# Performance work log

Hardware: AMD Instinct MI355X
Metric: run time of the kernel (lower is better)

The kernel has to match this reference:

```python
import math
import jax, jax.numpy as jnp
from jax import lax

D_MODEL = 1024
BATCH = 16
SEQ = 256
DEPTH = 2
DEC_BATCH = 4
DEC_SEQ = 2048
PAST_LEN = 256

GRID_W = 64
HEAD_DIM = 64
GQA_Q_HEADS = 8
GQA_KV_HEADS = 2
MLA_HEADS = 8
MLA_Q_RANK = 384
MLA_KV_RANK = 256
MLA_NOPE = 64
MLA_ROPE = 32
MLA_V = 64
HY_CH = 512
HY_ORDER = 2
HY_BANDS = 8
HY_EMB = 1 + 2 * HY_BANDS
HY_FFN = 64
HY_TARGET = 1e-2
HY_FAST_DECAY_PCT = 0.3
HY_SLOW_DECAY_PCT = 1.5
N_BRANCH = 3
BRANCH_W = 512
FFN_DIM = 2816
ROPE_THETA = 10000.0
Q_BLOCK = 128
EPS = 1e-6
MOD_CHUNKS = 6
SPLIT_SIZES = (GQA_Q_HEADS * HEAD_DIM, GQA_KV_HEADS * HEAD_DIM, GQA_KV_HEADS * HEAD_DIM,
               MLA_Q_RANK, MLA_KV_RANK, MLA_ROPE, 3 * HY_CH, N_BRANCH * D_MODEL)
IN_COLS = sum(SPLIT_SIZES)


def _split_points():
    pts, acc = [], 0
    for s in SPLIT_SIZES[:-1]:
        acc += s
        pts.append(acc)
    return pts


def rms_norm(x, g):
    xf = x.astype(jnp.float32)
    y = xf * lax.rsqrt(jnp.mean(xf * xf, axis=-1, keepdims=True) + EPS)
    return (y * g.astype(jnp.float32)).astype(x.dtype)


def grid_rope(L, rot_dim):
    rows = L // GRID_W
    row = jnp.repeat(jnp.arange(rows, dtype=jnp.float32), GRID_W)
    col = jnp.tile(jnp.arange(GRID_W, dtype=jnp.float32), rows)
    axis_dim = rot_dim // 2
    inv = ROPE_THETA ** (-jnp.arange(0, axis_dim, 2, dtype=jnp.float32) / axis_dim)
    ang = jnp.concatenate([row[:, None] * inv, col[:, None] * inv], axis=-1)
    return jnp.cos(ang), jnp.sin(ang)


def apply_rope(x, rope):
    cos, sin = rope
    shp = x.shape
    xr = x.astype(jnp.float32).reshape(shp[:-1] + (shp[-1] // 2, 2))
    x0, x1 = xr[..., 0], xr[..., 1]
    c = cos[:, None, :]
    s = sin[:, None, :]
    out = jnp.stack([x0 * c - x1 * s, x0 * s + x1 * c], axis=-1).reshape(shp)
    return out.astype(x.dtype)


def blocked_attention(q, k, v, scale):
    B, Lq, H, Dk = q.shape
    Hkv = k.shape[2]
    G = H // Hkv
    Dv = v.shape[-1]
    nb = Lq // Q_BLOCK
    qb = jnp.moveaxis(q.reshape(B, nb, Q_BLOCK, Hkv, G, Dk), 1, 0)

    def one_block(qblk):
        s = jnp.einsum("bqhgd,bkhd->bhgqk", qblk, k, preferred_element_type=jnp.float32) * scale
        p = jax.nn.softmax(s, axis=-1).astype(v.dtype)
        return jnp.einsum("bhgqk,bkhd->bqhgd", p, v)

    o = lax.map(one_block, qb)
    return jnp.moveaxis(o, 0, 1).reshape(B, Lq, H, Dv)


def dwconv3(x, w, b):
    xp = jnp.pad(x, ((0, 0), (1, 1), (0, 0)))
    return xp[:, :-2] * w[0] + xp[:, 1:-1] * w[1] + xp[:, 2:] * w[2] + b


def hyena_filters(L, w1, b1, w2, b2, w3, freq):
    f32 = jnp.float32
    t = jnp.arange(L, dtype=f32)
    tn = t / max(L - 1, 1)
    bands = jnp.linspace(1e-4, HY_BANDS - 1, HY_BANDS, dtype=f32)
    ang = (2.0 * math.pi / L) * t[:, None] * bands[None, :]
    z = jnp.concatenate([tn[:, None], jnp.cos(ang), -jnp.sin(ang)], axis=-1)
    freq = freq.astype(f32)
    h = jnp.sin(freq[0] * (z @ w1.astype(f32) + b1.astype(f32)))
    h = jnp.sin(freq[1] * (h @ w2.astype(f32) + b2.astype(f32)))
    h = (h @ w3.astype(f32)).reshape(L, 2, HY_ORDER, HY_CH)
    min_decay = math.log(HY_TARGET) / HY_FAST_DECAY_PCT
    max_decay = math.log(HY_TARGET) / HY_SLOW_DECAY_PCT
    deltas = jnp.abs(jnp.linspace(min_decay, max_decay, HY_CH, dtype=f32))
    window = jnp.exp(-tn[:, None] * deltas[None, :])
    h = h * window[:, None, None, :]
    fwd = h[:, 0]
    bwd = h[1:, 1]
    l1 = jnp.sum(jnp.abs(fwd), axis=0) + jnp.sum(jnp.abs(bwd), axis=0) + EPS
    fwd = fwd / l1
    bwd = bwd / l1
    kern = jnp.concatenate([fwd, jnp.zeros((1, HY_ORDER, HY_CH), f32), bwd[::-1]], axis=0)
    return jnp.fft.rfft(kern, axis=0)


def long_conv(u, kf):
    L = u.shape[1]
    uf = jnp.fft.rfft(u.astype(jnp.float32), n=2 * L, axis=1)
    return jnp.fft.irfft(uf * kf[None], n=2 * L, axis=1)[:, :L].astype(u.dtype)


def hyena_branch(hy_in, lp):
    L = hy_in.shape[1]
    u = dwconv3(hy_in, lp["hy_short_w"], lp["hy_short_b"])
    v, x1, x2 = jnp.split(u, 3, axis=-1)
    kf = hyena_filters(L, lp["hy_w1"], lp["hy_b1"], lp["hy_w2"], lp["hy_b2"], lp["hy_w3"], lp["hy_freq"])
    z = v
    for n, gate in enumerate((x1, x2)):
        z = gate * (long_conv(z, kf[:, n]) + lp["hy_bias"][n] * z)
    return z


def token_mixers(h, lp, ctx_cache, rope_a, rope_b):
    B, L, _ = h.shape
    proj = h @ lp["w_in"]
    q_a, k_a, v_a, cq, ckv, kpe, hy_in, gates = jnp.split(proj, _split_points(), axis=-1)
    q_a = rms_norm(q_a.reshape(B, L, GQA_Q_HEADS, HEAD_DIM), lp["gqa_q_norm"])
    k_a = rms_norm(k_a.reshape(B, L, GQA_KV_HEADS, HEAD_DIM), lp["gqa_k_norm"])
    v_a = v_a.reshape(B, L, GQA_KV_HEADS, HEAD_DIM)
    cq = rms_norm(cq, lp["mla_q_norm"])
    q_b = (cq @ lp["mla_w_uq"]).reshape(B, L, MLA_HEADS, MLA_NOPE + MLA_ROPE)
    q_nope, q_pe = q_b[..., :MLA_NOPE], q_b[..., MLA_NOPE:]
    ckv = rms_norm(ckv, lp["mla_kv_norm"])
    kpe = kpe[:, :, None, :]
    if ctx_cache is None:
        new_ctx = (k_a, v_a, ckv, kpe[:, :, 0])
        keys_a, vals_a, ckv_all, kpe_all = k_a, v_a, ckv, kpe
    else:
        new_ctx = None
        q_a = apply_rope(q_a, rope_a)
        q_pe = apply_rope(q_pe, rope_b)
        c_k, c_v, c_ckv, c_kpe = ctx_cache
        keys_a = jnp.concatenate([c_k, apply_rope(k_a, rope_a)], axis=1)
        vals_a = jnp.concatenate([c_v, v_a], axis=1)
        ckv_all = jnp.concatenate([c_ckv, ckv], axis=1)
        kpe_all = jnp.concatenate([c_kpe[:, :, None, :], apply_rope(kpe, rope_b)], axis=1)
    o_a = blocked_attention(q_a, keys_a, vals_a, HEAD_DIM ** -0.5).reshape(B, L, BRANCH_W)
    kv = (ckv_all @ lp["mla_w_ukv"]).reshape(B, -1, MLA_HEADS, MLA_NOPE + MLA_V)
    k_b = jnp.concatenate([kv[..., :MLA_NOPE], jnp.broadcast_to(kpe_all, kv.shape[:-1] + (MLA_ROPE,))], axis=-1)
    q_b = jnp.concatenate([q_nope, q_pe], axis=-1)
    o_b = blocked_attention(q_b, k_b, kv[..., MLA_NOPE:], (MLA_NOPE + MLA_ROPE) ** -0.5).reshape(B, L, BRANCH_W)
    o_c = hyena_branch(hy_in, lp)
    branches = jnp.einsum("nblc,ncd->nbld", jnp.stack([o_a, o_b, o_c]), lp["w_branch"])
    g = jax.nn.sigmoid(gates.reshape(B, L, N_BRANCH, D_MODEL))
    merged = jnp.einsum("blnd,nbld->bld", g, branches)
    return merged @ lp["w_out"], new_ctx


def conv_ffn(h, lp):
    u = dwconv3(h @ lp["ffn_up"], lp["ffn_conv_w"], lp["ffn_conv_b"])
    a, g = jnp.split(u, 2, axis=-1)
    return (jax.nn.silu(g) * a) @ lp["ffn_down"]


def trunk_layer(x, cond, lp, ctx_cache, rope_a, rope_b):
    mod = (jax.nn.silu(cond) @ lp["w_mod"] + lp["b_mod"])[:, None, :]
    sh1, sc1, g1, sh2, sc2, g2 = jnp.split(mod, MOD_CHUNKS, axis=-1)
    h = rms_norm(x, lp["norm1"]) * (1 + sc1) + sh1
    o, new_ctx = token_mixers(h, lp, ctx_cache, rope_a, rope_b)
    x = x + g1 * o
    h = rms_norm(x, lp["norm2"]) * (1 + sc2) + sh2
    x = x + g2 * conv_ffn(h, lp)
    return x, new_ctx


def setup_inputs(seed: int = 0) -> dict:
    key = jax.random.key(seed)
    keys = iter(jax.random.split(key, 48))
    f32 = jnp.float32
    D = D_MODEL

    def nrm(shape, scale):
        return jax.random.normal(next(keys), shape, f32) * scale

    def gain(shape):
        return 1.0 + nrm(shape, 0.05)

    return {
        "x_prompt": nrm((BATCH, SEQ, D), 1.0),
        "x_sample": nrm((DEC_BATCH, DEC_SEQ, D), 1.0),
        "cache_gqa_k": nrm((DEC_BATCH, DEPTH, PAST_LEN, GQA_KV_HEADS, HEAD_DIM), 1.0),
        "cache_gqa_v": nrm((DEC_BATCH, DEPTH, PAST_LEN, GQA_KV_HEADS, HEAD_DIM), 1.0),
        "cache_mla_ckv": nrm((DEC_BATCH, DEPTH, PAST_LEN, MLA_KV_RANK), 1.0),
        "cache_mla_kpe": nrm((DEC_BATCH, DEPTH, PAST_LEN, MLA_ROPE), 1.0),
        "c": nrm((DEC_BATCH, D), 1.0),
        "c_ctx": nrm((D,), 1.0),
        "w_mod": nrm((DEPTH, D, MOD_CHUNKS * D), 0.5 * D ** -0.5),
        "b_mod": nrm((DEPTH, MOD_CHUNKS * D), 0.01),
        "norm1": gain((DEPTH, D)),
        "norm2": gain((DEPTH, D)),
        "w_in": nrm((DEPTH, D, IN_COLS), D ** -0.5),
        "gqa_q_norm": gain((DEPTH, HEAD_DIM)),
        "gqa_k_norm": gain((DEPTH, HEAD_DIM)),
        "mla_q_norm": gain((DEPTH, MLA_Q_RANK)),
        "mla_kv_norm": gain((DEPTH, MLA_KV_RANK)),
        "mla_w_uq": nrm((DEPTH, MLA_Q_RANK, MLA_HEADS * (MLA_NOPE + MLA_ROPE)), MLA_Q_RANK ** -0.5),
        "mla_w_ukv": nrm((DEPTH, MLA_KV_RANK, MLA_HEADS * (MLA_NOPE + MLA_V)), MLA_KV_RANK ** -0.5),
        "hy_short_w": nrm((DEPTH, 3, 3 * HY_CH), 3 ** -0.5),
        "hy_short_b": nrm((DEPTH, 3 * HY_CH), 0.02),
        "hy_w1": nrm((DEPTH, HY_EMB, HY_FFN), HY_EMB ** -0.5),
        "hy_b1": nrm((DEPTH, HY_FFN), 0.1),
        "hy_w2": nrm((DEPTH, HY_FFN, HY_FFN), HY_FFN ** -0.5),
        "hy_b2": nrm((DEPTH, HY_FFN), 0.1),
        "hy_w3": nrm((DEPTH, HY_FFN, 2 * HY_ORDER * HY_CH), HY_FFN ** -0.5),
        "hy_freq": gain((DEPTH, 2, HY_FFN)),
        "hy_bias": nrm((DEPTH, HY_ORDER, HY_CH), 0.5),
        "w_branch": nrm((DEPTH, N_BRANCH, BRANCH_W, D), BRANCH_W ** -0.5),
        "w_out": nrm((DEPTH, D, D), D ** -0.5),
        "ffn_up": nrm((DEPTH, D, 2 * FFN_DIM), D ** -0.5),
        "ffn_conv_w": nrm((DEPTH, 3, 2 * FFN_DIM), 3 ** -0.5),
        "ffn_conv_b": nrm((DEPTH, 2 * FFN_DIM), 0.02),
        "ffn_down": nrm((DEPTH, FFN_DIM, D), FFN_DIM ** -0.5),
        "final_norm": gain((D,)),
    }


def reference(x_prompt, x_sample, cache_gqa_k, cache_gqa_v, cache_mla_ckv, cache_mla_kpe, c, c_ctx,
              w_mod, b_mod, norm1, norm2, w_in, gqa_q_norm, gqa_k_norm, mla_q_norm, mla_kv_norm,
              mla_w_uq, mla_w_ukv, hy_short_w, hy_short_b, hy_w1, hy_b1, hy_w2, hy_b2, hy_w3, hy_freq,
              hy_bias, w_branch, w_out, ffn_up, ffn_conv_w, ffn_conv_b, ffn_down, final_norm):
    L_lat = x_sample.shape[1]
    rope_a = grid_rope(L_lat, HEAD_DIM)
    rope_b = grid_rope(L_lat, MLA_ROPE)
    xp = x_prompt
# ... rest of the reference not shown
```

## Files before the change

kernel.hip:

```cpp
#include <hip/hip_runtime.h>
#include <hip/hip_cooperative_groups.h>
#include <cstdio>
#include <cstdint>
namespace cg = cooperative_groups;
namespace pg8 {
#define PG8_LAS __attribute__((address_space(3)))
typedef unsigned short bf16_t;
typedef short bf16x8 __attribute__((ext_vector_type(8)));
typedef float f32x4 __attribute__((ext_vector_type(4)));
typedef unsigned u32x4 __attribute__((ext_vector_type(4)));
constexpr int BM = 256, BK = 64, HALF = 128, HTB = HALF * BK * 2  , STAGE_BYTES = 8 * HTB, NXCD = 8, WGM = 8;

__host__ __device__ __forceinline__ int lds_byte(int r, int c) { const int st = (r >> 4) * 2 + (c >> 5), rr = r & 15, cc = c & 31, ob = rr * 64 + cc * 2; return st * 1024 + (ob ^ (((ob >> 9) & 1) << 5)); }
__host__ __device__ __forceinline__ void stage_rc(int b, int& R, int& C) { const int st = b / 1024, sb = b % 1024, swz = sb ^ (((sb >> 9) & 1) << 5); R = (st >> 1) * 16 + swz / 64; C = (st & 1) * 32 + (swz % 64) / 2; }
__host__ __device__ __forceinline__ int perm32(int rho) { const int n = rho >> 4, i = rho & 15; return 8 * (i >> 2) + 4 * n + (i & 3); }

struct Unit { int pm, pn, gi; };
struct Gemm { const bf16_t* A; const bf16_t* Bt; int M, N, K, lda, ldb; size_t gsA, gsB; };

struct StaticOrder {
    int nM, nN, nwg, G, c;
    __host__ __device__ void init(int M, int N, int G_, int c_) { nM = M / BM; nN = N / BM; nwg = nM * nN; G = G_; c = c_; }
    __host__ __device__ bool next(int i, Unit& u) const {
        const long L = (long)i * G + c; if (L >= nwg) return false;
        int wgid = (int)L; { const int q = nwg / NXCD, r = nwg % NXCD, xcd = wgid % NXCD, off = wgid / NXCD; wgid = (xcd < r ? xcd * (q + 1) : r * (q + 1) + (xcd - r) * q) + off; }
        const int nig = WGM * nN, gid = wgid / nig, fm = gid * WGM, gsz = (nM - fm) < WGM ? (nM - fm) : WGM;
        u.pm = fm + ((wgid % nig) % gsz); u.pn = (wgid % nig) / gsz; u.gi = 0; return true;
    }
    __device__ __forceinline__ void a_ready(const Unit&) const {}
    __device__ __forceinline__ void done(const Unit&) const {}
};
template <int NB> struct BatchOrder : StaticOrder {
    __host__ __device__ bool next(int i, Unit& u) const { if (i >= NB) return false; if (!StaticOrder::next(0, u)) return false; u.gi = i; return true; }
};


#ifndef GAS
#define GAS __attribute__((address_space(1)))
#endif
typedef float f32x2v __attribute__((ext_vector_type(2)));
typedef __bf16 bf16x2v __attribute__((ext_vector_type(2)));
__device__ __forceinline__ unsigned cvt_pk_bf16(float lo, float hi) { const f32x2v v = {lo, hi}; const bf16x2v b = __builtin_convertvector(v, bf16x2v); return __builtin_bit_cast(unsigned, b); }
__device__ __forceinline__ float sigm(float x) { return __builtin_amdgcn_rcpf(1.f + __expf(-x)); }
#define EPI_FOR _Pragma("unroll") for (int ai = 0; ai < 2; ++ai) _Pragma("unroll") for (int m = 0; m < 4; ++m) _Pragma("unroll") for (int bj = 0; bj < 2; ++bj)

template <int ACT  > struct EpiStore {
    static constexpr bool PERM = true, AFTER_DRAIN = false;
    bf16_t* O; int ld;
    __device__ __forceinline__ void operator()(const f32x4 (&acc)[2][2][4][2], const Unit& u, int wr, int wc, int fr, int fq) const {
        const int row0 = u.pm * BM + wr * 64 + fr, col0 = u.pn * BM + wc * 32 + 8 * fq;
        EPI_FOR { f32x4 v0 = acc[ai][bj][m][0], v1 = acc[ai][bj][m][1];
            if (ACT == 1) { v0 = (f32x4){sigm(v0[0]), sigm(v0[1]), sigm(v0[2]), sigm(v0[3])}; v1 = (f32x4){sigm(v1[0]), sigm(v1[1]), sigm(v1[2]), sigm(v1[3])}; }
            u32x4 w; w.x = cvt_pk_bf16(v0[0], v0[1]); w.y = cvt_pk_bf16(v0[2], v0[3]); w.z = cvt_pk_bf16(v1[0], v1[1]); w.w = cvt_pk_bf16(v1[2], v1[3]);
            *(GAS u32x4*)(O + (size_t)(row0 + ai * HALF + m * 16) * ld + col0 + bj * HALF) = w; }
    }
};
struct EpiSeg {
    static constexpr bool PERM = true, AFTER_DRAIN = false;
    bf16_t *QA, *KV, *CQ, *CKV, *HY;
    __device__ __forceinline__ void operator()(const f32x4 (&acc)[2][2][4][2], const Unit& u, int wr, int wc, int fr, int fq) const {
        bf16_t* base; int ld, coff; const int pn = u.pn;
        if (pn < 2) { base = QA; ld = 512; coff = 256 * pn; } else if (pn == 2) { base = KV; ld = 256; coff = 0; } else if (pn < 5) { base = CQ; ld = 512; coff = 256 * (pn - 3); }
        else if (pn == 5) { base = CKV; ld = 256; coff = 0; } else { base = HY; ld = 1536; coff = 256 * (pn - 6); }
        const int row0 = u.pm * BM + wr * 64 + fr, col0 = coff + wc * 32 + 8 * fq;
        EPI_FOR { const f32x4 v0 = acc[ai][bj][m][0], v1 = acc[ai][bj][m][1];
            u32x4 w; w.x = cvt_pk_bf16(v0[0], v0[1]); w.y = cvt_pk_bf16(v0[2], v0[3]); w.z = cvt_pk_bf16(v1[0], v1[1]); w.w = cvt_pk_bf16(v1[2], v1[3]);
            *(GAS u32x4*)(base + (size_t)(row0 + ai * HALF + m * 16) * ld + col0 + bj * HALF) = w; }
    }
};
struct EpiGate {
    static constexpr bool PERM = true, AFTER_DRAIN = false;
    bf16_t* S0;
    __device__ __forceinline__ void operator()(const f32x4 (&acc)[2][2][4][2], const Unit& u, int wr, int wc, int fr, int fq) const {
        const int n = u.pn >> 2; bf16_t* base = (bf16_t*)((unsigned char*)S0 + (size_t)n * (72u << 20) - (size_t)(n >> 1) * (48u << 20));
        const int row0 = u.pm * BM + wr * 64 + fr, col0 = (u.pn & 3) * BM + wc * 32 + 8 * fq;
        EPI_FOR { f32x4 v0 = acc[ai][bj][m][0], v1 = acc[ai][bj][m][1];
            v0 = (f32x4){sigm(v0[0]), sigm(v0[1]), sigm(v0[2]), sigm(v0[3])}; v1 = (f32x4){sigm(v1[0]), sigm(v1[1]), sigm(v1[2]), sigm(v1[3])};
            u32x4 w; w.x = cvt_pk_bf16(v0[0], v0[1]); w.y = cvt_pk_bf16(v0[2], v0[3]); w.z = cvt_pk_bf16(v1[0], v1[1]); w.w = cvt_pk_bf16(v1[2], v1[3]);
            *(GAS u32x4*)(base + (size_t)(row0 + ai * HALF + m * 16) * 1024 + col0 + bj * HALF) = w; }
    }
};
struct EpiMerge {
    static constexpr bool PERM = true, AFTER_DRAIN = false;
    const bf16_t* S0; bf16_t* M;
    __device__ __forceinline__ void operator()(const f32x4 (&acc)[2][2][4][2], const Unit& u, int wr, int wc, int fr, int fq) const {
        const int row0 = u.pm * BM + wr * 64 + fr, col0 = u.pn * BM + wc * 32 + 8 * fq;
        const int MODE = u.gi; const bf16_t* S = (const bf16_t*)((const unsigned char*)S0 + (size_t)u.gi * (72u << 20) - (size_t)(u.gi >> 1) * (48u << 20));
        EPI_FOR { const size_t off = (size_t)(row0 + ai * HALF + m * 16) * 1024 + col0 + bj * HALF;
            const u32x4 sw = *(const GAS u32x4*)(S + off);
            f32x4 s0 = (f32x4){__uint_as_float(sw.x << 16), __uint_as_float(sw.x & 0xffff0000u), __uint_as_float(sw.y << 16), __uint_as_float(sw.y & 0xffff0000u)};
            f32x4 s1 = (f32x4){__uint_as_float(sw.z << 16), __uint_as_float(sw.z & 0xffff0000u), __uint_as_float(sw.w << 16), __uint_as_float(sw.w & 0xffff0000u)};
            f32x4 v0 = acc[ai][bj][m][0] * s0, v1 = acc[ai][bj][m][1] * s1;
            if (MODE >= 1) { const u32x4 mw = *(const GAS u32x4*)(M + off);
                v0 = v0 + (f32x4){__uint_as_float(mw.x << 16), __uint_as_float(mw.x & 0xffff0000u), __uint_as_float(mw.y << 16), __uint_as_float(mw.y & 0xffff0000u)};
                v1 = v1 + (f32x4){__uint_as_float(mw.z << 16), __uint_as_float(mw.z & 0xffff0000u), __uint_as_float(mw.w << 16), __uint_as_float(mw.w & 0xffff0000u)}; }
            u32x4 w; w.x = cvt_pk_bf16(v0[0], v0[1]); w.y = cvt_pk_bf16(v0[2], v0[3]); w.z = cvt_pk_bf16(v1[0], v1[1]); w.w = cvt_pk_bf16(v1[2], v1[3]); *(GAS u32x4*)(M + off) = w; }
    }
};
struct EpiResid {
    static constexpr bool PERM = true, AFTER_DRAIN = false;
    float* X; const float* gate;
    __device__ __forceinline__ void operator()(const f32x4 (&acc)[2][2][4][2], const Unit& u, int wr, int wc, int fr, int fq) const {
        const int row0 = u.pm * BM + wr * 64 + fr, col0 = u.pn * BM + wc * 32 + 8 * fq;
        const int mrow = (u.pm < 16) ? 0 : 1 + ((u.pm - 16) >> 3);
        const float* gp = gate + (size_t)mrow * 6144 + col0;
        f32x4 g[2][2];
#pragma unroll
        for (int bj = 0; bj < 2; ++bj) { g[bj][0] = *(const GAS f32x4*)(gp + bj * HALF); g[bj][1] = *(const GAS f32x4*)(gp + bj * HALF + 4); }
        EPI_FOR { float* xp = X + (size_t)(row0 + ai * HALF + m * 16) * 1024 + col0 + bj * HALF;
            const f32x4 x0 = *(const GAS f32x4*)xp, x1 = *(const GAS f32x4*)(xp + 4);
            *(GAS f32x4*)xp = x0 + g[bj][0] * acc[ai][bj][m][0]; *(GAS f32x4*)(xp + 4) = x1 + g[bj][1] * acc[ai][bj][m][1]; }
    }
};

template <class Epi, class Sched, bool ALIGN_EPI = false, bool SP2 = false>
__device__ __forceinline__ void gemm_phase(PG8_LAS unsigned char* lds, const Gemm g, const Sched& S, const Epi& E) {
    int tid_l = threadIdx.x; asm volatile("" : "+v"(tid_l));
    const int tid = tid_l, wid = __builtin_amdgcn_readfirstlane(tid >> 6), lane = tid & 63, wr = wid >> 2, wc = wid & 3, fr = lane & 15, fq = lane >> 4;
    const int K = g.K, nt = K / BK;
    unsigned voffA[2], voffB[2];
// ... 87 lines not shown
#pragma unroll
        for (int a = 0; a < 2; ++a)
#pragma unroll
            for (int b = 0; b < 2; ++b)
#pragma unroll
                for (int m = 0; m < 4; ++m)
#pragma unroll
                    for (int n = 0; n < 2; ++n) acc[a][b][m][n] = (f32x4){0.f, 0.f, 0.f, 0.f};
        cur = nxt; cA = nA; cB = nB; ++ui;
        if constexpr (ALIGN_EPI) { if (wr == 1) PG8_BAR; }
    }
    PG8_WAIT_V(0);
    if constexpr (!ALIGN_EPI) { if (wr == 0) PG8_BAR; }
    PG8_BAR;
    if constexpr (Epi::AFTER_DRAIN) { E.fused(acc, cur, wr, wc, fr, fq, lds, wid, lane); S.done(cur); }
#undef PG8_SA
#undef PG8_SB
#undef PG8_STAGE
#undef PG8_LDA
#undef PG8_LDB
#undef PG8_MMA
#undef PG8_WAIT_V
#undef PG8_WAIT_L
#undef PG8_BAR
#undef PG8_SCHED
}
}

constexpr int TCTX = 4096, TLAT = 8192, TT = 12288, DM = 1024, NKEYROWS = 13312;
constexpr float EPSN = 1e-6f;
constexpr size_t MiB = 1u << 20;
constexpr size_t WS_MOD = 0, MOD_BYTES = 2 * 5 * 6144 * 4, WS_BAR = 262144, BAR_REGION = 16384, ZERO_BYTES = WS_BAR + 5 * BAR_REGION;
constexpr size_t WS_HID = 1 * MiB;
constexpr size_t WS_WIN = 3 * MiB, WS_WG = 9 * MiB, WS_WUQ = 15 * MiB, WS_WKN = 16 * MiB, WS_WVV = 16 * MiB + 262144, WS_WB = 17 * MiB, WS_WO = 20 * MiB, WS_WUP = 22 * MiB, WS_WDN = 33 * MiB;
constexpr size_t WS_U = 39 * MiB, WS_ACT = 171 * MiB, WS_HBF = 171 * MiB;
constexpr size_t WS_QA = 39 * MiB, WS_KVR = 51 * MiB, WS_CQ = 57 * MiB, WS_CKVR = 69 * MiB, WS_HYR = 75 * MiB, WS_OA = 75 * MiB, WS_OB = 87 * MiB, WS_OC = 99 * MiB;
constexpr size_t WS_UT = 111 * MiB, WS_QB = 147 * MiB, WS_CKVALL = 195 * MiB, WS_KPEALL = 202 * MiB, WS_KNB = 203 * MiB, WS_VTB = 216 * MiB, WS_KA = 229 * MiB, WS_VTA = 233 * MiB;
constexpr size_t WS_S0 = 39 * MiB, WS_S1 = 111 * MiB, WS_S2 = 135 * MiB, WS_MBF = 195 * MiB, WS_END = 256 * MiB;
constexpr int KA_LAT = 16 * 2 * 256 * 64;
constexpr int UT_LAT = 16 * 1536 * 256;
constexpr int OUT_K = 12582912, OUT_V = 13631488, OUT_CKV = 14680064, OUT_KPE = 16777216;
constexpr int LDS_BYTES = 147456;
constexpr int NPHASE = 24;

#ifndef GAS
#define GAS __attribute__((address_space(1)))
#endif
#define LAS __attribute__((address_space(3)))
typedef unsigned short bf16;
typedef unsigned v4u __attribute__((ext_vector_type(4)));
typedef unsigned v2u __attribute__((ext_vector_type(2)));
typedef float f32x4 __attribute__((ext_vector_type(4)));
typedef float f32x16 __attribute__((ext_vector_type(16)));
typedef short bf16x8 __attribute__((ext_vector_type(8)));
typedef short bf16x4 __attribute__((ext_vector_type(4)));
#define LDS_WAIT() asm volatile("s_waitcnt lgkmcnt(0)" ::: "memory")
__device__ __forceinline__ unsigned f2bf(float f) { unsigned u = __builtin_bit_cast(unsigned, f); return (u + 0x7fffu + ((u >> 16) & 1u)) >> 16; }
__device__ __forceinline__ unsigned pk2(float lo, float hi) { return f2bf(lo) | (f2bf(hi) << 16); }
__device__ __forceinline__ float bflo(unsigned w) { return __uint_as_float(w << 16); }
__device__ __forceinline__ float bfhi(unsigned w) { return __uint_as_float(w & 0xffff0000u); }
__device__ __forceinline__ float bf1(bf16 b) { return __uint_as_float(((unsigned)b) << 16); }
__device__ __forceinline__ void fsincos(float x, float& s, float& c) { float rev = x * 0.15915494309189535f; rev = rev - rintf(rev); s = __builtin_amdgcn_sinf(rev); c = __builtin_amdgcn_cosf(rev); }
__device__ __forceinline__ float fsin(float x) { float rev = x * 0.15915494309189535f; rev = rev - rintf(rev); return __builtin_amdgcn_sinf(rev); }
__device__ __forceinline__ float wave_sum(float v) {
#pragma unroll
    for (int o = 1; o < 64; o <<= 1) v += __shfl_xor(v, o);
    return v;
}
__device__ __forceinline__ void rope2(float& x0, float& x1, float ang) { float s, c; fsincos(ang, s, c); const float a = x0 * c - x1 * s, b = x0 * s + x1 * c; x0 = a; x1 = b; }
#define L2_10000 13.287712379549449f

// ... 61 lines not shown
        if (nloc == 0u) { xcd_barrier_complete(bar, b.x, nloc, nx); b.st[0] = nloc; b.st[1] = nx; }
        const unsigned old = xb_add(&bar[XB_XSUB(b.x)], 1u);
        const unsigned gen = old / nloc;
        if (old + 1u == (gen + 1u) * nloc) {
            __builtin_amdgcn_fence(__ATOMIC_RELEASE, "agent");
            asm volatile("s_waitcnt vmcnt(0)" ::: "memory");
            const unsigned og = xb_add(&bar[XB_TOP], 1u);
            const unsigned tg = og / nx;
            if (og + 1u == (tg + 1u) * nx) xb_add(&bar[XB_TOPGEN], 1u);
            else XB_SPIN(xb_ld(&bar[XB_TOPGEN]) == tg, bar);
            __builtin_amdgcn_fence(__ATOMIC_ACQUIRE, "agent");
            xb_add(&bar[XB_XGEN(b.x)], 1u);
            asm volatile("s_waitcnt vmcnt(0)" ::: "memory");
        } else {
            XB_SPIN(xb_ld(&bar[XB_XGEN(b.x)]) == gen, bar);
            __builtin_amdgcn_fence(__ATOMIC_ACQUIRE, "agent");
            asm volatile("s_waitcnt vmcnt(0)" ::: "memory");
        }
    }
    __syncthreads();
}


struct Args { const float* in[35]; float* out; unsigned char* ws; int ph_lo, ph_hi, li, pad; };

__device__ __forceinline__ void wconv_phase(const Args& a, int l, LAS unsigned char* lds, int gw, int NGW, int gt, int NGT, int wave, int lane) {
    LAS float* scr = (LAS float*)(lds + wave * 16384);
    unsigned char* ws = a.ws;
    bf16 *WIN = (bf16*)(ws + WS_WIN), *WG = (bf16*)(ws + WS_WG), *WUQ = (bf16*)(ws + WS_WUQ), *WKN = (bf16*)(ws + WS_WKN), *WVV = (bf16*)(ws + WS_WVV), *WB = (bf16*)(ws + WS_WB), *WO = (bf16*)(ws + WS_WO), *WUP = (bf16*)(ws + WS_WUP), *WDN = (bf16*)(ws + WS_WDN);
    constexpr int I1 = 16 * 189, I2 = 6 * 24, I3 = 4 * 32, I4 = 3 * 8 * 32, I5 = 16 * 32, I6 = 16 * 176, I7 = 44 * 32, NIT = I1 + I2 + I3 + I4 + I5 + I6 + I7;
    for (int it = gw; it < NIT; it += NGW) {
        int r = it;
        if (r < I1) { const int kb = r / 189, n0 = 32 * (r % 189); bf16* dst = WIN; int drow;
            if (n0 < 1152) drow = n0; else if (n0 < 1408) drow = n0 + 128; else if (n0 < 1440) drow = 1152 + (n0 - 1408); else if (n0 < 2976) drow = 1536 + (n0 - 1440); else { dst = WG; drow = n0 - 2976; }
            transpose_item(a.in[12] + (size_t)l * 1024 * 6048, 6048, 64 * kb, n0, dst, 1024, drow, scr, lane); continue; } r -= I1;
        if (r < I2) { const int kb = r / 24, n0 = 32 * (r % 24); transpose_item(a.in[17] + (size_t)l * 384 * 768, 768, 64 * kb, n0, WUQ, 384, n0, scr, lane); continue; } r -= I2;
        if (r < I3) { const int kb = r / 32, n0 = 32 * (r % 32); const int h = n0 >> 7, c0 = n0 & 127;
            transpose_item(a.in[18] + (size_t)l * 256 * 1024, 1024, 64 * kb, n0, (c0 < 64) ? WKN : WVV, 256, h * 64 + (c0 & 63), scr, lane); continue; } r -= I3;
        if (r < I4) { const int n = r / 256, q = r % 256, kb = q / 32, n0 = 32 * (q % 32);
            transpose_item(a.in[28] + ((size_t)l * 3 + n) * 512 * 1024, 1024, 64 * kb, n0, WB + (size_t)n * 1024 * 512, 512, n0, scr, lane); continue; } r -= I4;
        if (r < I5) { const int kb = r / 32, n0 = 32 * (r % 32); transpose_item(a.in[29] + (size_t)l * 1024 * 1024, 1024, 64 * kb, n0, WO, 1024, n0, scr, lane); continue; } r -= I5;
        if (r < I6) { const int kb = r / 176, n0 = 32 * (r % 176); transpose_item(a.in[30] + (size_t)l * 1024 * 5632, 5632, 64 * kb, n0, WUP, 1024, n0, scr, lane); continue; } r -= I6;
        { const int kb = r / 32, n0 = 32 * (r % 32); transpose_item(a.in[33] + (size_t)l * 2816 * 1024, 1024, 64 * kb, n0, WDN, 2816, n0, scr, lane); }
    }
    for (int i = gt; i < 96 * 1024 / 8; i += NGT) *(GAS v4u*)(WIN + (size_t)1184 * 1024 + (size_t)i * 8) = (v4u){0u, 0u, 0u, 0u};
}

__device__ __forceinline__ void norm_phase(const Args& a, int l, int which, bool first, int gw, int NGW, int lane) {
    const GAS float* mod = (const GAS float*)(a.ws + WS_MOD) + (size_t)l * 5 * 6144;
    GAS bf16* HBF = (GAS bf16*)(a.ws + WS_HBF);
    const GAS float* gv = (const GAS float*)((which == 0) ? a.in[10] + l * 1024 : (which == 1) ? a.in[11] + l * 1024 : a.in[34]);
    GAS float* outp = (GAS float*)a.out;
    const int shoff = (which == 0) ? 0 : 3072, scoff = shoff + 1024;
    #pragma unroll 1
    for (int row0 = gw; row0 < TT; row0 += 4 * NGW) {
        f32x4 v[4][4];
#pragma unroll
        for (int q = 0; q < 4; ++q) { const int row = row0 + q * NGW; const int rr = row < TT ? row : row0;
            const GAS float* src = first ? (const GAS float*)(rr < TCTX ? a.in[0] + (size_t)rr * DM : a.in[1] + (size_t)(rr - TCTX) * DM) : (const GAS float*)(outp + (size_t)rr * DM);
#pragma unroll
            for (int j = 0; j < 4; ++j) v[q][j] = *(const GAS f32x4*)(src + 4 * lane + 256 * j); }
#pragma unroll
        for (int q = 0; q < 4; ++q) { const int row = row0 + q * NGW; if (row >= TT) continue;
            float ss = 0.f;
#pragma unroll
            for (int j = 0; j < 4; ++j) ss += (v[q][j].x * v[q][j].x + v[q][j].y * v[q][j].y) + (v[q][j].z * v[q][j].z + v[q][j].w * v[q][j].w);
            if (first) {
#pragma unroll
                for (int j = 0; j < 4; ++j) *(GAS f32x4*)(outp + (size_t)row * DM + 4 * lane + 256 * j) = v[q][j]; }
            const float rs = rsqrtf(wave_sum(ss) * (1.f / DM) + EPSN);
            const int mrow = row < TCTX ? 0 : 1 + ((row - TCTX) >> 11);
            const GAS float* mp = mod + (size_t)mrow * 6144;
#pragma unroll
            for (int j = 0; j < 4; ++j) { const int col = 4 * lane + 256 * j; const f32x4 g = *(const GAS f32x4*)(gv + col);
                if (which == 2) { *(GAS f32x4*)(outp + (size_t)row * DM + col) = v[q][j] * rs * g; }
                else { const f32x4 sc = *(const GAS f32x4*)(mp + scoff + col), sh = *(const GAS f32x4*)(mp + shoff + col);
                    const f32x4 y = v[q][j] * rs * g * (sc + 1.f) + sh;
                    *(GAS v2u*)(HBF + (size_t)row * DM + col) = (v2u){pk2(y.x, y.y), pk2(y.z, y.w)}; } } }
    }
}
__device__ __forceinline__ void p0_mod_hid(const Args& a, LAS unsigned char* lds, int bid, int G, int tid, int gw, int NGW, int lane) {
    float* mod = (float*)(a.ws + WS_MOD);
    LAS float* sc = (LAS float*)lds;
// ... 373 lines not shown
template <class T> __device__ __forceinline__ T* asglobal(T* p) { return (T*)(GAS T*)p; }
__global__ void __launch_bounds__(512, 2) mega_fwd(Args a) {
    extern __shared__ __attribute__((aligned(16))) unsigned char lds_raw[];
    LAS unsigned char* lds = (LAS unsigned char*)lds_raw;
    cg::grid_group grid = cg::this_grid();
    const int bid = blockIdx.x;
    using pg8::Gemm; using pg8::StaticOrder;
    const int ph_lo = a.ph_lo, ph_hi = a.ph_hi;
    volatile LAS unsigned* MISC = (volatile LAS unsigned*)(lds + LDS_BYTES - 64);
    if (threadIdx.x < 16) MISC[threadIdx.x] = 0u;
    __syncthreads();
    if (ph_hi > NPHASE) { __syncthreads(); grid.sync(); }
    XcdBarrier bar = xcd_barrier_post((unsigned*)(a.ws + WS_BAR + (size_t)a.li * BAR_REGION), MISC);
#pragma unroll 1
    for (int ph = ph_lo; ph < ph_hi; ++ph) {
        int tid = threadIdx.x; asm volatile("" : "+v"(tid));
        int G = gridDim.x; asm volatile("" : "+s"(G)); const int NGW = G * 8, NGT = G * 512;
        unsigned char* ws = a.ws; asm volatile("" : "+s"(ws));
#if defined(__HIP_DEVICE_COMPILE__)
#define ASSUME_GLOBAL(p) __builtin_assume(!__builtin_amdgcn_is_shared((const void*)(p)) && !__builtin_amdgcn_is_private((const void*)(p)))
#else
#define ASSUME_GLOBAL(p) ((void)0)
#endif
        ASSUME_GLOBAL(ws); ASSUME_GLOBAL(a.ws); ASSUME_GLOBAL(a.out);
#pragma unroll
        for (int i = 0; i < 35; ++i) ASSUME_GLOBAL(a.in[i]);
        const int lane = tid & 63, wave = __builtin_amdgcn_readfirstlane(tid >> 6), gw = bid * 8 + wave, gt = bid * 512 + tid;
        const int l = (ph >= 1 && ph < 23) ? (ph - 1) / 11 : 0, sub = (ph >= 1 && ph < 23) ? (ph - 1) % 11 : -1;
        float* mod = (float*)(ws + WS_MOD) + (size_t)l * 5 * 6144;
        if (PH_ON(11) && ph == 0) { p0_mod_hid(a, lds, bid, G, tid, gw, NGW, lane); wconv_phase(a, 0, lds, gw, NGW, gt, NGT, wave, lane); }
        else if (PH_ON(12) && ph == 23) { norm_phase(a, 0, 2, false, gw, NGW, lane); }
        else if (PH_ON(0) && sub == 0) { if (l == 1) wconv_phase(a, 1, lds, gw, NGW, gt, NGT, wave, lane); norm_phase(a, l, 0, l == 0, gw, NGW, lane); }
        else if (PH_ON(1) && sub == 1) {
            Gemm g{(const bf16*)(ws + WS_HBF), (const bf16*)(ws + WS_WIN), TT, 3072, 1024, 1024, 1024}; StaticOrder S; S.init(TT, 3072, G, bid);
            pg8::EpiSeg E{(bf16*)(ws + WS_QA), (bf16*)(ws + WS_KVR), (bf16*)(ws + WS_CQ), (bf16*)(ws + WS_CKVR), (bf16*)(ws + WS_HYR)};
            pg8::gemm_phase<pg8::EpiSeg, StaticOrder, true, true>(lds, g, S, E);
        }
        else if (PH_ON(2) && sub == 2) { post_phase(a, l, lds, bid, G, tid, gw, NGW, gt, NGT, lane); }
        else if (PH_ON(3) && sub == 3) {
#pragma unroll 1
            for (int q = 0; q < 3; ++q) {
                Gemm g; StaticOrder S; pg8::EpiStore<0> E;
                if (q == 0) { g = Gemm{(const bf16*)(ws + WS_CQ), (const bf16*)(ws + WS_WUQ), TT, 768, 384, 512, 384}; S.init(TT, 768, G, bid); E = pg8::EpiStore<0>{(bf16*)(ws + WS_QB), 768}; }
                else if (q == 1) { g = Gemm{(const bf16*)(ws + WS_CKVALL), (const bf16*)(ws + WS_WKN), NKEYROWS, 512, 256, 256, 256}; S.init(NKEYROWS, 512, G, (bid + G - 144 % G) % G); E = pg8::EpiStore<0>{(bf16*)(ws + WS_KNB), 512}; }
                else { g = Gemm{(const bf16*)(ws + WS_WVV), (const bf16*)(ws + WS_CKVALL), 512, NKEYROWS, 256, 256, 256}; S.init(512, NKEYROWS, G, (bid + G - 248 % G) % G); E = pg8::EpiStore<0>{(bf16*)(ws + WS_VTB), NKEYROWS}; }
                pg8::gemm_phase<pg8::EpiStore<0>, StaticOrder, true, true>(lds, g, S, E);
            }
        }
        else if (PH_ON(4) && sub == 4) {
            const bf16 *QA = (const bf16*)(ws + WS_QA), *QB = (const bf16*)(ws + WS_QB), *KA = (const bf16*)(ws + WS_KA), *VTA = (const bf16*)(ws + WS_VTA);
            const bf16 *KNB = (const bf16*)(ws + WS_KNB), *VTB = (const bf16*)(ws + WS_VTB), *KPE = (const bf16*)(ws + WS_KPEALL);
            bf16 *OA = (bf16*)(ws + WS_OA), *OB = (bf16*)(ws + WS_OB);
            const float slA = 0.125f * 1.4426950408889634f, slB = 0.10206207261596575f * 1.4426950408889634f;
            const int sel = a.pad;
            for (int it = bid; it < 1792; it += G) {
                { const bool is_hy = (it >= 512 && it < 1024) || it >= 1280; if ((sel == 1 && is_hy) || (sel == 2 && !is_hy)) continue; }
                if (it < 256 || (it >= 1024 && it < 1152)) {
                    const bool lat = it < 256; const int u = lat ? (G == 256 ? ((bid & 7) * 4 + (bid >> 6)) * 8 + ((bid >> 3) & 7) : it) : it - 1024;
                    const int b = lat ? u >> 6 : u >> 3, hh = lat ? (u >> 3) & 7 : u & 7, qb = lat ? u & 7 : 0;
                    const int row0 = lat ? TCTX + b * 2048 + qb * 256 : b * 256, key0 = lat ? TCTX + b * 2304 : b * 256;
                    attn_unit<96>(lds, tid, QB + (size_t)row0 * 768 + hh * 96, 768, KNB + (size_t)key0 * 512 + hh * 64, 512, KPE + (size_t)key0 * 32, VTB + (size_t)(hh * 64) * NKEYROWS + key0, NKEYROWS,
                                  lat ? 2304 : 256, OB + (size_t)row0 * 512 + hh * 64, 512, slB, lat, qb * 256);
                } else if (it < 512 || (it >= 1152 && it < 1280)) {
                    const bool lat = it < 512; const int u = lat ? (G == 256 ? ((bid & 7) * 4 + (bid >> 6)) * 8 + ((bid >> 3) & 7) : it - 256) : it - 1152;
                    const int b = lat ? u >> 6 : u >> 3, hh = lat ? (u >> 3) & 7 : u & 7, qb = lat ? u & 7 : 0, kvh = hh >> 2;
                    const int row0 = lat ? TCTX + b * 2048 + qb * 256 : b * 256, nk = lat ? 2304 : 256;
                    const size_t kbase = lat ? (size_t)KA_LAT + (size_t)(b * 2 + kvh) * 2304 * 64 : (size_t)(b * 2 + kvh) * 256 * 64;
                    attn_unit<64>(lds, tid, QA + (size_t)row0 * 512 + hh * 64, 512, KA + kbase, 64, nullptr, VTA + kbase, nk, nk, OA + (size_t)row0 * 512 + hh * 64, 512, slA, false, 0);
                } else if (it < 1024) { hyena_unit<true>(a, l, it - 512, lds, tid); }
                else { hyena_unit<false>(a, l, it - 1280, lds, tid); }
            }
        }
        else if (PH_ON(5) && sub == 5) {
            static_assert(WS_S1 == WS_S0 + 72 * MiB && WS_S2 == WS_S0 + 96 * MiB, "gate buffer arithmetic");
            bf16 *S0 = (bf16*)(ws + WS_S0), *MBF = (bf16*)(ws + WS_MBF);
            { Gemm g{(const bf16*)(ws + WS_HBF), (const bf16*)(ws + WS_WG), TT, 3072, 1024, 1024, 1024}; StaticOrder S; S.init(TT, 3072, G, bid);
              pg8::EpiGate E{S0}; pg8::gemm_phase<pg8::EpiGate, StaticOrder, true, true>(lds, g, S, E); }
            xcd_barrier(bar);
            { Gemm g{(const bf16*)(ws + WS_OA), (const bf16*)(ws + WS_WB), TT, 1024, 512, 512, 512, (size_t)TT * 512 * 2, (size_t)1024 * 512 * 2};
              pg8::BatchOrder<3> S; S.init(TT, 1024, G, bid);
              pg8::EpiMerge E{S0, MBF}; pg8::gemm_phase<pg8::EpiMerge, pg8::BatchOrder<3>, true, true>(lds, g, S, E); }
        }
        else if (PH_ON(6) && sub == 6) {
            Gemm g{(const bf16*)(ws + WS_MBF), (const bf16*)(ws + WS_WO), TT, 1024, 1024, 1024, 1024}; StaticOrder S; S.init(TT, 1024, G, bid);
            pg8::EpiResid E{a.out, mod + 2048}; pg8::gemm_phase<pg8::EpiResid, StaticOrder, true, true>(lds, g, S, E);
        }
        else if (PH_ON(7) && sub == 7) { norm_phase(a, l, 1, false, gw, NGW, lane); }
        else if (PH_ON(8) && sub == 8) {
            Gemm g{(const bf16*)(ws + WS_HBF), (const bf16*)(ws + WS_WUP), TT, 5632, 1024, 1024, 1024}; StaticOrder S; S.init(TT, 5632, G, bid);
            pg8::EpiStore<0> E{(bf16*)(ws + WS_U), 5632}; pg8::gemm_phase<pg8::EpiStore<0>, StaticOrder, true, true>(lds, g, S, E);
        }
        else if (PH_ON(9) && sub == 9) { ffnconv_phase(a, l, gt, NGT); }
        else if (PH_ON(10) && sub == 10) {
            Gemm g{(const bf16*)(ws + WS_ACT), (const bf16*)(ws + WS_WDN), TT, 1024, 2816, 2816, 2816}; StaticOrder S; S.init(TT, 1024, G, bid);
            pg8::EpiResid E{a.out, mod + 5120}; pg8::gemm_phase<pg8::EpiResid, StaticOrder, true, true>(lds, g, S, E);
        }
#ifdef EXTRA_SYNCS
        for (int q = 0; q < EXTRA_SYNCS; ++q) { __syncthreads(); grid.sync(); }
#endif
        if (ph + 1 < ph_hi) xcd_barrier(bar);
    }
}

extern "C" void kernel_launch(void* const* d_in, const int* in_sizes, int n_in, void* d_out, int out_size, void* d_ws, size_t ws_size, hipStream_t stream) {
    static int grid = 0;
    if (grid == 0) {
        if (n_in != 35 || ws_size < WS_END) { fprintf(stderr, "kernel_launch: unexpected n_in %d / ws %zu\n", n_in, ws_size); grid = -1; return; }
        int dev = 0, cus = 0, per_cu = 0;
        if (hipGetDevice(&dev) != hipSuccess || hipDeviceGetAttribute(&cus, hipDeviceAttributeMultiprocessorCount, dev) != hipSuccess) { grid = -1; return; }
// ... 36 lines not shown
```

Measured before the change: 2.087 ms.

## Fold first gate projection into combined input GEMM with sigmoid epilogue

Extends the phase-1 input projection from 3072 to 4096 output columns so the first 1024 gate columns are computed alongside the branch projections, with a sigmoid applied in the segmented epilogue. The phase-5 gate GEMM shrinks from 3072 to 2048 columns. To make this work, the first normed activations get their own buffer (WS_HBF1) so they survive until phase 5, and the workspace layout and gate-buffer address arithmetic are reshuffled. The aim is a larger, better-occupied GEMM and a smaller later one, at the cost of a denser memory map and more complex offset logic. An unused PairOrder/EpiPair pair is also added.

```diff
diff --git a/kernel.hip b/kernel.hip
--- a/kernel.hip
+++ b/kernel.hip
@@ -30,6 +30,13 @@
     __device__ __forceinline__ void a_ready(const Unit&) const {}
     __device__ __forceinline__ void done(const Unit&) const {}
 };
+template <int N0, int N1, int NN0, int NN1> struct PairOrder {
+    int G, c;
+    __host__ __device__ bool next(int i, Unit& u) const { const int L = i * G + c; if (L >= N0 + N1) return false;
+        if (L < N0) { u.pm = L / NN0; u.pn = L % NN0; u.gi = 0; } else { const int q = L - N0; u.pm = q / NN1; u.pn = q % NN1; u.gi = 1; } return true; }
+    __device__ __forceinline__ void a_ready(const Unit&) const {}
+    __device__ __forceinline__ void done(const Unit&) const {}
+};
 template <int NB> struct BatchOrder : StaticOrder {
     __host__ __device__ bool next(int i, Unit& u) const { if (i >= NB) return false; if (!StaticOrder::next(0, u)) return false; u.gi = i; return true; }
 };
@@ -55,15 +62,28 @@
             *(GAS u32x4*)(O + (size_t)(row0 + ai * HALF + m * 16) * ld + col0 + bj * HALF) = w; }
     }
 };
+struct EpiPair {
+    static constexpr bool PERM = true, AFTER_DRAIN = false;
+    bf16_t *O0, *O1; int ld0, ld1;
+    __device__ __forceinline__ void operator()(const f32x4 (&acc)[2][2][4][2], const Unit& u, int wr, int wc, int fr, int fq) const {
+        bf16_t* O = u.gi ? O1 : O0; const int ld = u.gi ? ld1 : ld0;
+        const int row0 = u.pm * BM + wr * 64 + fr, col0 = u.pn * BM + wc * 32 + 8 * fq;
+        EPI_FOR { const f32x4 v0 = acc[ai][bj][m][0], v1 = acc[ai][bj][m][1];
+            u32x4 w; w.x = cvt_pk_bf16(v0[0], v0[1]); w.y = cvt_pk_bf16(v0[2], v0[3]); w.z = cvt_pk_bf16(v1[0], v1[1]); w.w = cvt_pk_bf16(v1[2], v1[3]);
+            *(GAS u32x4*)(O + (size_t)(row0 + ai * HALF + m * 16) * ld + col0 + bj * HALF) = w; }
+    }
+};
 struct EpiSeg {
     static constexpr bool PERM = true, AFTER_DRAIN = false;
-    bf16_t *QA, *KV, *CQ, *CKV, *HY;
+    bf16_t *QA, *KV, *CQ, *CKV, *HY, *S0;
     __device__ __forceinline__ void operator()(const f32x4 (&acc)[2][2][4][2], const Unit& u, int wr, int wc, int fr, int fq) const {
         bf16_t* base; int ld, coff; const int pn = u.pn;
         if (pn < 2) { base = QA; ld = 512; coff = 256 * pn; } else if (pn == 2) { base = KV; ld = 256; coff = 0; } else if (pn < 5) { base = CQ; ld = 512; coff = 256 * (pn - 3); }
-        else if (pn == 5) { base = CKV; ld = 256; coff = 0; } else { base = HY; ld = 1536; coff = 256 * (pn - 6); }
+        else if (pn == 5) { base = CKV; ld = 256; coff = 0; } else if (pn < 12) { base = HY; ld = 1536; coff = 256 * (pn - 6); } else { base = S0; ld = 1024; coff = 256 * (pn - 12); }
+        const bool gate = pn >= 12;
         const int row0 = u.pm * BM + wr * 64 + fr, col0 = coff + wc * 32 + 8 * fq;
-        EPI_FOR { const f32x4 v0 = acc[ai][bj][m][0], v1 = acc[ai][bj][m][1];
+        EPI_FOR { f32x4 v0 = acc[ai][bj][m][0], v1 = acc[ai][bj][m][1];
+            if (gate) { v0 = (f32x4){sigm(v0[0]), sigm(v0[1]), sigm(v0[2]), sigm(v0[3])}; v1 = (f32x4){sigm(v1[0]), sigm(v1[1]), sigm(v1[2]), sigm(v1[3])}; }
             u32x4 w; w.x = cvt_pk_bf16(v0[0], v0[1]); w.y = cvt_pk_bf16(v0[2], v0[3]); w.z = cvt_pk_bf16(v1[0], v1[1]); w.w = cvt_pk_bf16(v1[2], v1[3]);
             *(GAS u32x4*)(base + (size_t)(row0 + ai * HALF + m * 16) * ld + col0 + bj * HALF) = w; }
     }
@@ -72,7 +92,7 @@
     static constexpr bool PERM = true, AFTER_DRAIN = false;
     bf16_t* S0;
     __device__ __forceinline__ void operator()(const f32x4 (&acc)[2][2][4][2], const Unit& u, int wr, int wc, int fr, int fq) const {
-        const int n = u.pn >> 2; bf16_t* base = (bf16_t*)((unsigned char*)S0 + (size_t)n * (72u << 20) - (size_t)(n >> 1) * (48u << 20));
+        const int n = 1 + (u.pn >> 2); bf16_t* base = (bf16_t*)((unsigned char*)S0 - (size_t)((n + 1) >> 1) * (121u << 20) + (size_t)(n >> 1) * (24u << 20));
         const int row0 = u.pm * BM + wr * 64 + fr, col0 = (u.pn & 3) * BM + wc * 32 + 8 * fq;
         EPI_FOR { f32x4 v0 = acc[ai][bj][m][0], v1 = acc[ai][bj][m][1];
             v0 = (f32x4){sigm(v0[0]), sigm(v0[1]), sigm(v0[2]), sigm(v0[3])}; v1 = (f32x4){sigm(v1[0]), sigm(v1[1]), sigm(v1[2]), sigm(v1[3])};
@@ -85,7 +105,7 @@
     const bf16_t* S0; bf16_t* M;
     __device__ __forceinline__ void operator()(const f32x4 (&acc)[2][2][4][2], const Unit& u, int wr, int wc, int fr, int fq) const {
         const int row0 = u.pm * BM + wr * 64 + fr, col0 = u.pn * BM + wc * 32 + 8 * fq;
-        const int MODE = u.gi; const bf16_t* S = (const bf16_t*)((const unsigned char*)S0 + (size_t)u.gi * (72u << 20) - (size_t)(u.gi >> 1) * (48u << 20));
+        const int MODE = u.gi; const bf16_t* S = (const bf16_t*)((const unsigned char*)S0 - (size_t)((u.gi + 1) >> 1) * (121u << 20) + (size_t)(u.gi >> 1) * (24u << 20));
         EPI_FOR { const size_t off = (size_t)(row0 + ai * HALF + m * 16) * 1024 + col0 + bj * HALF;
             const u32x4 sw = *(const GAS u32x4*)(S + off);
             f32x4 s0 = (f32x4){__uint_as_float(sw.x << 16), __uint_as_float(sw.x & 0xffff0000u), __uint_as_float(sw.y << 16), __uint_as_float(sw.y & 0xffff0000u)};
@@ -239,11 +259,11 @@
 constexpr size_t MiB = 1u << 20;
 constexpr size_t WS_MOD = 0, MOD_BYTES = 2 * 5 * 6144 * 4, WS_BAR = 262144, BAR_REGION = 16384, ZERO_BYTES = WS_BAR + 5 * BAR_REGION;
 constexpr size_t WS_HID = 1 * MiB;
-constexpr size_t WS_WIN = 3 * MiB, WS_WG = 9 * MiB, WS_WUQ = 15 * MiB, WS_WKN = 16 * MiB, WS_WVV = 16 * MiB + 262144, WS_WB = 17 * MiB, WS_WO = 20 * MiB, WS_WUP = 22 * MiB, WS_WDN = 33 * MiB;
-constexpr size_t WS_U = 39 * MiB, WS_ACT = 171 * MiB, WS_HBF = 171 * MiB;
+constexpr size_t WS_WIN = 3 * MiB  , WS_WG = 11 * MiB  , WS_WUQ = 15 * MiB, WS_WKN = 16 * MiB, WS_WVV = 16 * MiB + 262144, WS_WB = 17 * MiB, WS_WO = 20 * MiB, WS_WUP = 22 * MiB, WS_WDN = 33 * MiB;
+constexpr size_t WS_U = 39 * MiB, WS_ACT = 171 * MiB, WS_HBF = 171 * MiB  , WS_HBF1 = 165 * MiB  ;
 constexpr size_t WS_QA = 39 * MiB, WS_KVR = 51 * MiB, WS_CQ = 57 * MiB, WS_CKVR = 69 * MiB, WS_HYR = 75 * MiB, WS_OA = 75 * MiB, WS_OB = 87 * MiB, WS_OC = 99 * MiB;
-constexpr size_t WS_UT = 111 * MiB, WS_QB = 147 * MiB, WS_CKVALL = 195 * MiB, WS_KPEALL = 202 * MiB, WS_KNB = 203 * MiB, WS_VTB = 216 * MiB, WS_KA = 229 * MiB, WS_VTA = 233 * MiB;
-constexpr size_t WS_S0 = 39 * MiB, WS_S1 = 111 * MiB, WS_S2 = 135 * MiB, WS_MBF = 195 * MiB, WS_END = 256 * MiB;
+constexpr size_t WS_UT = 111 * MiB, WS_QB = 147 * MiB, WS_CKVALL = 189 * MiB, WS_KPEALL = 196 * MiB, WS_KNB = 197 * MiB, WS_VTB = 210 * MiB, WS_KA = 223 * MiB, WS_VTA = 227 * MiB;
+constexpr size_t WS_S0 = 232 * MiB  , WS_S1 = 111 * MiB, WS_S2 = 135 * MiB, WS_MBF = 195 * MiB, WS_END = 256 * MiB;
 constexpr int KA_LAT = 16 * 2 * 256 * 64;
 constexpr int UT_LAT = 16 * 1536 * 256;
 constexpr int OUT_K = 12582912, OUT_V = 13631488, OUT_CKV = 14680064, OUT_KPE = 16777216;
@@ -371,7 +391,7 @@
     for (int it = gw; it < NIT; it += NGW) {
         int r = it;
         if (r < I1) { const int kb = r / 189, n0 = 32 * (r % 189); bf16* dst = WIN; int drow;
-            if (n0 < 1152) drow = n0; else if (n0 < 1408) drow = n0 + 128; else if (n0 < 1440) drow = 1152 + (n0 - 1408); else if (n0 < 2976) drow = 1536 + (n0 - 1440); else { dst = WG; drow = n0 - 2976; }
+            if (n0 < 1152) drow = n0; else if (n0 < 1408) drow = n0 + 128; else if (n0 < 1440) drow = 1152 + (n0 - 1408); else if (n0 < 2976) drow = 1536 + (n0 - 1440); else if (n0 < 4000) drow = 3072 + (n0 - 2976); else { dst = WG; drow = n0 - 4000; }
             transpose_item(a.in[12] + (size_t)l * 1024 * 6048, 6048, 64 * kb, n0, dst, 1024, drow, scr, lane); continue; } r -= I1;
         if (r < I2) { const int kb = r / 24, n0 = 32 * (r % 24); transpose_item(a.in[17] + (size_t)l * 384 * 768, 768, 64 * kb, n0, WUQ, 384, n0, scr, lane); continue; } r -= I2;
         if (r < I3) { const int kb = r / 32, n0 = 32 * (r % 32); const int h = n0 >> 7, c0 = n0 & 127;
@@ -387,7 +407,7 @@
 
 __device__ __forceinline__ void norm_phase(const Args& a, int l, int which, bool first, int gw, int NGW, int lane) {
     const GAS float* mod = (const GAS float*)(a.ws + WS_MOD) + (size_t)l * 5 * 6144;
-    GAS bf16* HBF = (GAS bf16*)(a.ws + WS_HBF);
+    GAS bf16* HBF = (GAS bf16*)(a.ws + (which == 0 ? WS_HBF1 : WS_HBF));
     const GAS float* gv = (const GAS float*)((which == 0) ? a.in[10] + l * 1024 : (which == 1) ? a.in[11] + l * 1024 : a.in[34]);
     GAS float* outp = (GAS float*)a.out;
     const int shoff = (which == 0) ? 0 : 3072, scoff = shoff + 1024;
@@ -827,8 +847,8 @@
         else if (PH_ON(12) && ph == 23) { norm_phase(a, 0, 2, false, gw, NGW, lane); }
         else if (PH_ON(0) && sub == 0) { if (l == 1) wconv_phase(a, 1, lds, gw, NGW, gt, NGT, wave, lane); norm_phase(a, l, 0, l == 0, gw, NGW, lane); }
         else if (PH_ON(1) && sub == 1) {
-            Gemm g{(const bf16*)(ws + WS_HBF), (const bf16*)(ws + WS_WIN), TT, 3072, 1024, 1024, 1024}; StaticOrder S; S.init(TT, 3072, G, bid);
-            pg8::EpiSeg E{(bf16*)(ws + WS_QA), (bf16*)(ws + WS_KVR), (bf16*)(ws + WS_CQ), (bf16*)(ws + WS_CKVR), (bf16*)(ws + WS_HYR)};
+            Gemm g{(const bf16*)(ws + WS_HBF1), (const bf16*)(ws + WS_WIN), TT, 4096, 1024, 1024, 1024}; StaticOrder S; S.init(TT, 4096, G, bid);
+            pg8::EpiSeg E{(bf16*)(ws + WS_QA), (bf16*)(ws + WS_KVR), (bf16*)(ws + WS_CQ), (bf16*)(ws + WS_CKVR), (bf16*)(ws + WS_HYR), (bf16*)(ws + WS_S0)};
             pg8::gemm_phase<pg8::EpiSeg, StaticOrder, true, true>(lds, g, S, E);
         }
         else if (PH_ON(2) && sub == 2) { post_phase(a, l, lds, bid, G, tid, gw, NGW, gt, NGT, lane); }
@@ -867,9 +887,9 @@
             }
         }
         else if (PH_ON(5) && sub == 5) {
-            static_assert(WS_S1 == WS_S0 + 72 * MiB && WS_S2 == WS_S0 + 96 * MiB, "gate buffer arithmetic");
+            static_assert(WS_S1 + 121 * MiB == WS_S0 && WS_S2 + 97 * MiB == WS_S0, "gate buffer arithmetic");
             bf16 *S0 = (bf16*)(ws + WS_S0), *MBF = (bf16*)(ws + WS_MBF);
-            { Gemm g{(const bf16*)(ws + WS_HBF), (const bf16*)(ws + WS_WG), TT, 3072, 1024, 1024, 1024}; StaticOrder S; S.init(TT, 3072, G, bid);
+            { Gemm g{(const bf16*)(ws + WS_HBF1), (const bf16*)(ws + WS_WG), TT, 2048, 1024, 1024, 1024}; StaticOrder S; S.init(TT, 2048, G, bid);
               pg8::EpiGate E{S0}; pg8::gemm_phase<pg8::EpiGate, StaticOrder, true, true>(lds, g, S, E); }
             xcd_barrier(bar);
             { Gemm g{(const bf16*)(ws + WS_OA), (const bf16*)(ws + WS_WB), TT, 1024, 512, 512, 512, (size_t)TT * 512 * 2, (size_t)1024 * 512 * 2};
```

Result: no change. 2.060 ms (-1.3%).
